# Kernel optimization log

Hardware: AMD Instinct MI355X
Metric: run time of the kernel (lower is better)

Reference implementation:

```python
import math
import jax, jax.numpy as jnp
from jax import lax

D_MODEL = 1024
BATCH = 4
SEQ = 4096
DEPTH = 2

GRID_W = 64
CTX_LEN = 256
HEAD_DIM = 64
ATTN_SCALE = HEAD_DIM ** -0.5
Q_BLOCK = 128
ROPE_BASE = 10000.0
ROPE_AXIS_DIM = HEAD_DIM // 2
ROPE_PAIRS_PER_AXIS = ROPE_AXIS_DIM // 2
EPS = 1e-6

POOL_WINDOWS = (2, 4, 8, 16)
POOL_GROUPS = len(POOL_WINDOWS)
POOL_WIDTH = D_MODEL // 2
POOL_GROUP_DIM = POOL_WIDTH // POOL_GROUPS

DIFF_HEADS = D_MODEL // 256
DIFF_WIDTH = DIFF_HEADS * 2 * HEAD_DIM

GQA_HEADS = D_MODEL // 128
GQA_KV_HEADS = GQA_HEADS // 4
GQA_GROUP = GQA_HEADS // GQA_KV_HEADS
GQA_WIDTH = GQA_HEADS * HEAD_DIM
GQA_KV_WIDTH = GQA_KV_HEADS * HEAD_DIM

N_BRANCH = 3
D_FF = 4 * D_MODEL

Q_SIDE_SPLITS = (POOL_WIDTH, POOL_WIDTH + DIFF_WIDTH, POOL_WIDTH + DIFF_WIDTH + GQA_WIDTH)
KV_OFF = POOL_WIDTH + DIFF_WIDTH + GQA_WIDTH + N_BRANCH * D_MODEL
KV_SPLITS = (DIFF_WIDTH, 2 * DIFF_WIDTH, 2 * DIFF_WIDTH + GQA_KV_WIDTH)
IN_WIDTH = KV_OFF + 2 * DIFF_WIDTH + 2 * GQA_KV_WIDTH


def _rms_norm(x, g):
    xf = x.astype(jnp.float32)
    y = xf * lax.rsqrt(jnp.mean(xf * xf, axis=-1, keepdims=True) + EPS)
    return (y * g.astype(jnp.float32)).astype(x.dtype)


def _modulate(h, shift, scale):
    return h * (1 + scale) + shift


def _rope_tables(rows):
    row = jnp.repeat(jnp.arange(rows), GRID_W).astype(jnp.float32)
    col = jnp.tile(jnp.arange(GRID_W), rows).astype(jnp.float32)
    inv = 1.0 / (ROPE_BASE ** (jnp.arange(ROPE_PAIRS_PER_AXIS, dtype=jnp.float32) * 2.0 / ROPE_AXIS_DIM))
    ang = jnp.concatenate([row[:, None] * inv, col[:, None] * inv], axis=-1)
    return jnp.cos(ang), jnp.sin(ang)


def _rope(x, cos, sin):
    xf = x.astype(jnp.float32).reshape(x.shape[:-1] + (HEAD_DIM // 2, 2))
    x0, x1 = xf[..., 0], xf[..., 1]
    out = jnp.stack([x0 * cos - x1 * sin, x0 * sin + x1 * cos], axis=-1)
    return out.reshape(x.shape).astype(x.dtype)


def _heads(x, n):
    b, l, w = x.shape
    return x.reshape(b, l, n, w // n).transpose(0, 2, 1, 3)


def _merge_heads(o):
    b, h, l, d = o.shape
    return o.transpose(0, 2, 1, 3).reshape(b, l, h * d)


def _probs(s):
    return jax.nn.softmax(s.astype(jnp.float32) * ATTN_SCALE, axis=-1)


def _sweep_query_blocks(block_fn, queries):
    n = queries[0].shape[-2]
    nb = n // Q_BLOCK

    def split(q):
        q = q.reshape(q.shape[:-2] + (nb, Q_BLOCK, q.shape[-1]))
        return jnp.moveaxis(q, -3, 0)

    out = lax.map(lambda blk: block_fn(*blk), tuple(split(q) for q in queries))
    out = jnp.moveaxis(out, 0, -3)
    return out.reshape(out.shape[:-3] + (n, out.shape[-1]))


def _pool_mixer(z, w_grp, scale):
    b, l, _ = z.shape
    zg = z.reshape(b, l, POOL_GROUPS, POOL_GROUP_DIM)
    zf = zg.astype(jnp.float32)
    cs = jnp.concatenate([jnp.zeros((b, 1, POOL_GROUPS, POOL_GROUP_DIM), jnp.float32),
                          jnp.cumsum(zf, axis=1)], axis=1)
    t = jnp.arange(l)
    means = []
    for g, w in enumerate(POOL_WINDOWS):
        lo = jnp.clip(t - w // 2, 0, l)
        hi = jnp.clip(t + w // 2, 0, l)
        cnt = (hi - lo).astype(jnp.float32)[None, :, None]
        means.append((cs[:, hi, g] - cs[:, lo, g]) / cnt)
    pooled = (jnp.stack(means, axis=2) - zf).astype(z.dtype)
    mixed = jnp.einsum('blgc,gcd->blgd', pooled, w_grp)
    return mixed.reshape(b, l, POOL_WIDTH) * scale


def _diff_lambda(lq1, lk1, lq2, lk2, lam_init):
    def e(a, b):
        return jnp.exp(jnp.sum(a.astype(jnp.float32) * b.astype(jnp.float32)))
    return e(lq1, lk1) - e(lq2, lk2) + lam_init


def _diff_attention(q1, q2, k1, k2, v, lam, sub_gain, lam_init):
    def block(a, b):
        p = (_probs(jnp.einsum('bhqd,bhkd->bhqk', a, k1))
             - lam * _probs(jnp.einsum('bhqd,bhkd->bhqk', b, k2)))
        return jnp.einsum('bhqk,bhkd->bhqd', p.astype(v.dtype), v)

    o = _sweep_query_blocks(block, (q1, q2))
    o = _rms_norm(o, sub_gain) * (1.0 - lam_init)
    return _merge_heads(o)


def _gq_attention(q, k, v):
    b, h, l, d = q.shape
    qg = q.reshape(b, GQA_KV_HEADS, GQA_GROUP, l, d)

    def block(a):
        p = _probs(jnp.einsum('bhgqd,bhkd->bhgqk', a, k))
        return jnp.einsum('bhgqk,bhkd->bhgqd', p.astype(v.dtype), v)

    o = _sweep_query_blocks(block, (qg,))
    return _merge_heads(o.reshape(b, h, l, d))


def _kv_heads(kv_part, k_gain, cos, sin):
    dk, dv, gk, gv = jnp.split(kv_part, KV_SPLITS, axis=-1)
    dk = _heads(dk, DIFF_HEADS)
    k1, k2 = dk[..., :HEAD_DIM], dk[..., HEAD_DIM:]
    dv = _heads(dv, DIFF_HEADS)
    gk = _rms_norm(_heads(gk, GQA_KV_HEADS), k_gain)
    gv = _heads(gv, GQA_KV_HEADS)
    if cos is not None:
        k1, k2, gk = _rope(k1, cos, sin), _rope(k2, cos, sin), _rope(gk, cos, sin)
    return (k1, k2, dv, gk, gv)


def _mix(q_part, keys, lp, lam, lam_init, cos, sin):
    pool_in, dq, gq, gates = jnp.split(q_part, Q_SIDE_SPLITS, axis=-1)
    k1, k2, dv, gk, gv = keys
    dq = _heads(dq, DIFF_HEADS)
    q1, q2 = dq[..., :HEAD_DIM], dq[..., HEAD_DIM:]
    gq = _rms_norm(_heads(gq, GQA_HEADS), lp['gqa_q_norm'])
    if cos is not None:
        q1, q2, gq = _rope(q1, cos, sin), _rope(q2, cos, sin), _rope(gq, cos, sin)
    pool_out = _pool_mixer(pool_in, lp['w_pool_grp'], lp['pool_scale'])
    diff_out = _diff_attention(q1, q2, k1, k2, dv, lam, lp['diff_subln'], lam_init)
    gqa_out = _gq_attention(gq, gk, gv)
    b, l, _ = gates.shape
    g = jax.nn.sigmoid(gates.reshape(b, l, N_BRANCH, D_MODEL))
    merged = (g[:, :, 0] * (pool_out @ lp['w_pool_out'])
              + g[:, :, 1] * (diff_out @ lp['w_diff_out'])
              + g[:, :, 2] * (gqa_out @ lp['w_gqa_out']))
    return merged @ lp['w_o']


def _mlp(h, w1, w2):
    return jnp.square(jax.nn.relu(h @ w1)) @ w2


def _layer(x, ctx, c, c_ctx, lp, lam_init, cos, sin, update_ctx):
    sh_a, sc_a, gt_a, sh_f, sc_f, gt_f = jnp.split(
        (jax.nn.silu(c) @ lp['w_mod'] + lp['b_mod'])[:, None, :], 6, axis=-1)
    csh_a, csc_a, cgt_a, csh_f, csc_f, cgt_f = jnp.split(
        jax.nn.silu(c_ctx) @ lp['w_mod'] + lp['b_mod'], 6, axis=-1)
    lam = _diff_lambda(lp['lambda_q1'], lp['lambda_k1'], lp['lambda_q2'], lp['lambda_k2'], lam_init)

    h_lat = _modulate(_rms_norm(x, lp['g_pre_mix']), sh_a, sc_a)
    h_ctx = _modulate(_rms_norm(ctx, lp['g_pre_mix']), csh_a, csc_a)

    p_lat = h_lat @ lp['w_in']
    p_ctx = h_ctx @ lp['w_in'] if update_ctx else h_ctx @ lp['w_in'][:, KV_OFF:]
    ctx_kv = _kv_heads(p_ctx[..., -(IN_WIDTH - KV_OFF):], lp['gqa_k_norm'], None, None)
    lat_kv = _kv_heads(p_lat[..., KV_OFF:], lp['gqa_k_norm'], cos, sin)
    keys = tuple(jnp.concatenate([kc, kl], axis=2) for kc, kl in zip(ctx_kv, lat_kv))

    y_lat = _mix(p_lat[..., :KV_OFF], keys, lp, lam, lam_init, cos, sin)
    x = x + gt_a * _rms_norm(y_lat, lp['g_post_mix'])
    hf = _modulate(_rms_norm(x, lp['g_pre_ffn']), sh_f, sc_f)
    x = x + gt_f * _rms_norm(_mlp(hf, lp['w_ff1'], lp['w_ff2']), lp['g_post_ffn'])

    if update_ctx:
        y_ctx = _mix(p_ctx[..., :KV_OFF], ctx_kv, lp, lam, lam_init, None, None)
        ctx = ctx + cgt_a * _rms_norm(y_ctx, lp['g_post_mix'])
        hc = _modulate(_rms_norm(ctx, lp['g_pre_ffn']), csh_f, csc_f)
        ctx = ctx + cgt_f * _rms_norm(_mlp(hc, lp['w_ff1'], lp['w_ff2']), lp['g_post_ffn'])
    return x, ctx


def setup_inputs(seed: int = 0) -> dict:
    key = jax.random.key(seed)
    ks = jax.random.split(key, 32)

    def nrm(k, shape, scale):
        return jax.random.normal(k, shape, jnp.float32) * scale

    def gain(k, shape):
        return 1.0 + 0.02 * jax.random.normal(k, shape, jnp.float32)

    return {
        'x': nrm(ks[0], (BATCH, SEQ, D_MODEL), 1.0),
        'c': nrm(ks[1], (BATCH, D_MODEL), 1.0),
        'ctx': nrm(ks[2], (BATCH, CTX_LEN, D_MODEL), 1.0),
        'c_ctx': nrm(ks[3], (D_MODEL,), 1.0),
        'w_mod': nrm(ks[4], (DEPTH, D_MODEL, 6 * D_MODEL), D_MODEL ** -0.5),
        'b_mod': nrm(ks[5], (DEPTH, 6 * D_MODEL), 0.01),
        'g_pre_mix': gain(ks[6], (DEPTH, D_MODEL)),
        'g_post_mix': gain(ks[7], (DEPTH, D_MODEL)),
        'g_pre_ffn': gain(ks[8], (DEPTH, D_MODEL)),
        'g_post_ffn': gain(ks[9], (DEPTH, D_MODEL)),
        'w_in': nrm(ks[10], (DEPTH, D_MODEL, IN_WIDTH), D_MODEL ** -0.5),
        'w_pool_grp': nrm(ks[11], (DEPTH, POOL_GROUPS, POOL_GROUP_DIM, POOL_GROUP_DIM), POOL_GROUP_DIM ** -0.5),
        'pool_scale': gain(ks[12], (DEPTH, POOL_WIDTH)),
        'lambda_q1': nrm(ks[13], (DEPTH, HEAD_DIM), 0.1),
        'lambda_k1': nrm(ks[14], (DEPTH, HEAD_DIM), 0.1),
        'lambda_q2': nrm(ks[15], (DEPTH, HEAD_DIM), 0.1),
        'lambda_k2': nrm(ks[16], (DEPTH, HEAD_DIM), 0.1),
        'diff_subln': gain(ks[17], (DEPTH, 2 * HEAD_DIM)),
        'gqa_q_norm': gain(ks[18], (DEPTH, HEAD_DIM)),
# ... rest of the reference not shown
```

## Files before the change

kernel.hip:

```cpp
#include <hip/hip_runtime.h>
#include <hip/hip_cooperative_groups.h>
#include <cstdio>
#include <cstdint>

namespace pg8 {
#define PG8_LAS __attribute__((address_space(3)))
typedef unsigned short bf16_t;
typedef short bf16x8 __attribute__((ext_vector_type(8)));
typedef float f32x4 __attribute__((ext_vector_type(4)));
typedef unsigned u32x4 __attribute__((ext_vector_type(4)));
constexpr int BM = 256, BK = 64, HALF = 128, HTB = HALF * BK * 2  , STAGE_BYTES = 8 * HTB, NXCD = 8, WGM = 8;

__host__ __device__ __forceinline__ int lds_byte(int r, int c) { const int st = (r >> 4) * 2 + (c >> 5), rr = r & 15, cc = c & 31, ob = rr * 64 + cc * 2; return st * 1024 + (ob ^ (((ob >> 9) & 1) << 5)); }
__host__ __device__ __forceinline__ void stage_rc(int b, int& R, int& C) { const int st = b / 1024, sb = b % 1024, swz = sb ^ (((sb >> 9) & 1) << 5); R = (st >> 1) * 16 + swz / 64; C = (st & 1) * 32 + (swz % 64) / 2; }
__host__ __device__ __forceinline__ int perm32(int rho) { const int n = rho >> 4, i = rho & 15; return 8 * (i >> 2) + 4 * n + (i & 3); }

struct Unit { const char* A; const char* B; int lda, ldb, nt, pm, pn, seg; };
struct Gemm { const bf16_t* A; const bf16_t* Bt; int M, N, K; };

struct StaticOrder {
    int nM, nN, nwg, G, c;
    __host__ __device__ __forceinline__ void init(int M, int N, int G_, int c_) { nM = M / BM; nN = N / BM; nwg = nM * nN; G = G_; c = c_; }
    __host__ __device__ __forceinline__ bool next(int i, Unit& u) const {
        const long L = (long)i * G + c; if (L >= nwg) return false;
// ... 330 lines not shown
    const lds_cptr vp_=vp0+sl_prev; \
    VRD(0); SBAR(); float sacc=(P0[0]+P0[1]); \
    GAPA(C0=__builtin_amdgcn_mfma_f32_32x32x16_bf16(kf[0],qr[0],negm,0,0,0), P0[2],P0[3],P0[4],P0[5],     pw0[0]=PKW(P0,0), pw0[1]=PKW(P0,2), pw0); \
    VRD(4); SBAR(); GAPA(C1=__builtin_amdgcn_mfma_f32_32x32x16_bf16(kf[1],qr[0],negm,0,0,0), P0[6],P0[7],P0[8],P0[9],     pw0[2]=PKW(P0,4), pw0[3]=PKW(P0,6), pw0); \
    VRD(1); SBAR(); GAPA(C0=__builtin_amdgcn_mfma_f32_32x32x16_bf16(kf[2],qr[1],C0,0,0,0),   P0[10],P0[11],P0[12],P0[13], pw1[0]=PKW(P0,8), pw1[1]=PKW(P0,10), pw1); \
    VRD(5); SBAR(); GAPA(C1=__builtin_amdgcn_mfma_f32_32x32x16_bf16(kf[3],qr[1],C1,0,0,0),   P0[14],P0[15],P1[0],P1[1],   pw1[2]=PKW(P0,12),pw1[3]=PKW(P0,14), pw1); \
    VRD(2); SBAR(); GAPA(C0=__builtin_amdgcn_mfma_f32_32x32x16_bf16(kf[4],qr[2],C0,0,0,0),   P1[2],P1[3],P1[4],P1[5],     pw2[0]=PKW(P1,0), pw2[1]=PKW(P1,2), pw2); \
    VRD(6); SBAR(); GAPA(C1=__builtin_amdgcn_mfma_f32_32x32x16_bf16(kf[5],qr[2],C1,0,0,0),   P1[6],P1[7],P1[8],P1[9],     pw2[2]=PKW(P1,4), pw2[3]=PKW(P1,6), pw2); \
    VRD(3); SBAR(); GAPA(C0=__builtin_amdgcn_mfma_f32_32x32x16_bf16(kf[6],qr[3],C0,0,0,0),   P1[10],P1[11],P1[12],P1[13], pw3[0]=PKW(P1,8), pw3[1]=PKW(P1,10), pw3); \
    VRD(7); SBAR(); GAPA(C1=__builtin_amdgcn_mfma_f32_32x32x16_bf16(kf[7],qr[3],C1,0,0,0),   P1[14],P1[15],0.f,0.f,       pw3[2]=PKW(P1,12),pw3[3]=PKW(P1,14), pw3); \
    l_reg+=sacc; \
    if(GK){DMA_K((t)+3,sl_cur);} if(GV){DMA_V((t)+1,sl_next);} \
    CMASK(C0,C1,t); \
    { float a=MX3(C0[0],C0[1],C1[0]),b=MX3(C0[2],C0[3],C1[1]); a=MX3(a,C1[2],C1[3]); \
      _Pragma("unroll") for(int r=4;r<16;r+=4){a=MX3(a,C0[r],C0[r+1]);b=MX3(b,C0[r+2],C0[r+3]);a=MX3(a,C1[r],C1[r+1]);b=MX3(b,C1[r+2],C1[r+3]);} \
      float rm=__builtin_fmaxf(a,b); { auto rr=__builtin_amdgcn_permlane32_swap(__float_as_uint(rm),__float_as_uint(rm),false,false); rm=__builtin_fmaxf(__uint_as_float(rr[0]),__uint_as_float(rr[1])); } \
      resc=false; \
      if(__builtin_expect(__any(rm>(float)THRL),0)){ const float dl=__builtin_fmaxf(rm,0.f); mhat+=dl; \
        _Pragma("unroll") for(int r=0;r<16;++r){C0[r]-=dl;C1[r]-=dl;} \
        _Pragma("unroll") for(int r=0;r<16;++r)negm[r]=-mhat; asm volatile("":"+v"(negm)); \
        const float f=__builtin_amdgcn_exp2f(-dl); l_reg*=f; if(hi==0)wsf[r32]=f; resc=true; } } \
    SBAR(); \
    GAPB(o[0]=__builtin_amdgcn_mfma_f32_32x32x16_bf16(PAF(0),VFR(0),o[0],0,0,0), C0,0); \
    GAPB(o[1]=__builtin_amdgcn_mfma_f32_32x32x16_bf16(PAF(0),VFR(4),o[1],0,0,0), C0,4); \
    KRD(GL,0); GAPB(o[0]=__builtin_amdgcn_mfma_f32_32x32x16_bf16(PAF(1),VFR(1),o[0],0,0,0), C0,8); \
    KRD(GL,1); GAPB(o[1]=__builtin_amdgcn_mfma_f32_32x32x16_bf16(PAF(1),VFR(5),o[1],0,0,0), C0,12); \
    KRD(GL,2); GAPB(o[0]=__builtin_amdgcn_mfma_f32_32x32x16_bf16(PAF(2),VFR(2),o[0],0,0,0), C1,0); \
    KRD(GL,3); GAPB(o[1]=__builtin_amdgcn_mfma_f32_32x32x16_bf16(PAF(2),VFR(6),o[1],0,0,0), C1,4); \
    GAPB(o[0]=__builtin_amdgcn_mfma_f32_32x32x16_bf16(PAF(3),VFR(3),o[0],0,0,0), C1,8); \
    GAPB(o[1]=__builtin_amdgcn_mfma_f32_32x32x16_bf16(PAF(3),VFR(7),o[1],0,0,0), C1,12); \
    }while(0)
  int t=1;
  #undef CMASK
  #define CMASK(P0,P1,t) do{}while(0)
  for(;t+5<NT;t+=2){
    STEP(pB0,pB1,pA0,pA1,t,true,true,true);     WAIT_BAR(2); RESC(); ROT();
    STEP(pA0,pA1,pB0,pB1,t+1,true,true,true);   WAIT_BAR(2); RESC(); ROT();
  }
  #undef CMASK
  #define CMASK(P0,P1,t) do{}while(0)
  #define ENDW(tt) do{ if((tt)+3<NT){WAIT_BAR(2);} else if((tt)+2<NT){WAIT_BAR(1);} else {WAIT_BAR(0);} }while(0)
  for(;t+1<NT;t+=2){
    STEP(pB0,pB1,pA0,pA1,t,(t+3<NT),(t+1<NT),(t+1<NT));       ENDW(t);   RESC(); ROT();
    STEP(pA0,pA1,pB0,pB1,t+1,(t+4<NT),(t+2<NT),(t+2<NT));     ENDW(t+1); RESC(); ROT();
  }
  STEP(pB0,pB1,pA0,pA1,NT-1,false,false,false); RESC();
  { float sacc=pB0[0]+pB0[1]; _Pragma("unroll") for(int r=2;r<16;++r)sacc+=pB0[r]; _Pragma("unroll") for(int r=0;r<16;++r)sacc+=pB1[r]; l_reg+=sacc;
    pw0=(u32x4){PKW(pB0,0),PKW(pB0,2),PKW(pB0,4),PKW(pB0,6)};pw1=(u32x4){PKW(pB0,8),PKW(pB0,10),PKW(pB0,12),PKW(pB0,14)};pw2=(u32x4){PKW(pB1,0),PKW(pB1,2),PKW(pB1,4),PKW(pB1,6)};pw3=(u32x4){PKW(pB1,8),PKW(pB1,10),PKW(pB1,12),PKW(pB1,14)};
    SBAR(); pv(o,vb0+sl_cur,PAF(0),PAF(1),PAF(2),PAF(3)); }
  #undef PKW
  #undef PAF
  #undef VFR
  #undef PIN
  #undef MX3
  #undef GAPA
  #undef GAPB
  #undef EX
  #undef VRD
  #undef KRD
  #undef STEP
  #undef ENDW
  {auto rr=__builtin_amdgcn_permlane32_swap(__float_as_uint(l_reg),__float_as_uint(l_reg),false,false);l_reg=__uint_as_float(rr[0])+__uint_as_float(rr[1]);}
  if(hi==0)wsf[32+r32]=l_reg;asm volatile("s_waitcnt lgkmcnt(0)":::"memory");
  float rli[16];
  #pragma unroll
  for(int r=0;r<16;++r)rli[r]=__builtin_amdgcn_rcpf(wsf[32+crow(r,hi)]);
  bf16*Ow=Ow0+(long)(wid*QBLK)*pos_;
  { bf16*stg=(bf16*)(shm+LDS_OST)+wid*2048;
    #pragma unroll
    for(int r=0;r<16;++r){const int orow=crow(r,hi);
      #pragma unroll
      for(int d0=0;d0<2;++d0)stg[orow*64+d0*32+r32]=__float2bfloat16(o[d0][r]*rli[r]);}
    asm volatile("s_waitcnt lgkmcnt(0)":::"memory");
    #pragma unroll
    for(int i=0;i<4;++i){const int row=i*8+(lane>>3),ch=lane&7; const u32x4 v=*(const u32x4*)(stg+row*64+ch*8); ATTN_STORE16(Ow+(long)row*pos_+ch*8,v);} }
  asm volatile("s_waitcnt lgkmcnt(0)\n\ts_barrier":::"memory");
  #undef DMA_K
  #undef DMA_V
  #undef CMASK
  #undef START
  #undef RESC
  #undef ROT
}
constexpr int ATTN_LDS_BYTES=LDS_BYTES;
#undef SBAR
#undef WAIT_BAR
}
struct Args { const float* in[26]; float* out; unsigned char* ws; };

template <int ACT  > struct EpiAct {
    static constexpr bool PERM = true, AFTER_DRAIN = false;
    bf16_t* O; int ldc;
    __device__ __forceinline__ void operator()(const pg8::f32x4 (&acc)[2][2][4][2], const pg8::Unit& u, int wr, int wc, int fr, int fq) const {
        const int row0 = u.pm * 256 + wr * 64 + fr, col0 = u.pn * 256 + wc * 32 + 8 * fq;
#pragma unroll
        for (int ai = 0; ai < 2; ++ai)
#pragma unroll
            for (int m = 0; m < 4; ++m) { bf16_t* rowp = O + (size_t)(row0 + ai * 128 + m * 16) * ldc + col0;
#pragma unroll
                for (int bj = 0; bj < 2; ++bj) { float v[8];
#pragma unroll
                    for (int i = 0; i < 4; ++i) { v[i] = acc[ai][bj][m][0][i]; v[4 + i] = acc[ai][bj][m][1][i]; }
#pragma unroll
                    for (int i = 0; i < 8; ++i) {
                        if (ACT == 1) v[i] = 1.f / (1.f + __expf(-v[i]));
                        if (ACT == 2) { const float r = fmaxf(v[i], 0.f); v[i] = r * r; } }
                    pg8::u32x4 w; w.x = pg8::cvt_pk_bf16(v[0], v[1]); w.y = pg8::cvt_pk_bf16(v[2], v[3]); w.z = pg8::cvt_pk_bf16(v[4], v[5]); w.w = pg8::cvt_pk_bf16(v[6], v[7]);
                    *(pg8::u32x4*)(rowp + bj * 128) = w; } }
    }
};
struct EpiF32 {
    static constexpr bool PERM = true, AFTER_DRAIN = false;
    float* O; int ldc;
    __device__ __forceinline__ void operator()(const pg8::f32x4 (&acc)[2][2][4][2], const pg8::Unit& u, int wr, int wc, int fr, int fq) const {
        const int row0 = u.pm * 256 + wr * 64 + fr, col0 = u.pn * 256 + wc * 32 + 8 * fq;
#pragma unroll
        for (int ai = 0; ai < 2; ++ai)
#pragma unroll
            for (int m = 0; m < 4; ++m) { float* rowp = O + (size_t)(row0 + ai * 128 + m * 16) * ldc + col0;
#pragma unroll
                for (int bj = 0; bj < 2; ++bj) { *(pg8::f32x4*)(rowp + bj * 128) = acc[ai][bj][m][0]; *(pg8::f32x4*)(rowp + bj * 128 + 4) = acc[ai][bj][m][1]; } }
    }
};
struct EpiBranch {
    static constexpr bool PERM = true, AFTER_DRAIN = false;
    bf16_t* GO; float* ACC; int mode;
    __device__ __forceinline__ void fin(const pg8::u32x4 g, const pg8::f32x4 a0, const pg8::f32x4 a1, pg8::f32x4 v0, pg8::f32x4 v1, size_t idx) const {
        v0[0] *= bflo(g.x); v0[1] *= bfhi(g.x); v0[2] *= bflo(g.y); v0[3] *= bfhi(g.y);
        v1[0] *= bflo(g.z); v1[1] *= bfhi(g.z); v1[2] *= bflo(g.w); v1[3] *= bfhi(g.w);
        if (mode > 0) { v0 += a0; v1 += a1; }
        if (mode < 2) { *(pg8::f32x4*)(ACC + idx) = v0; *(pg8::f32x4*)(ACC + idx + 4) = v1; }
        else { pg8::u32x4 w; w.x = pg8::cvt_pk_bf16(v0[0], v0[1]); w.y = pg8::cvt_pk_bf16(v0[2], v0[3]); w.z = pg8::cvt_pk_bf16(v1[0], v1[1]); w.w = pg8::cvt_pk_bf16(v1[2], v1[3]); *(pg8::u32x4*)(GO + idx) = w; }
    }
    __device__ __forceinline__ void operator()(const pg8::f32x4 (&acc)[2][2][4][2], const pg8::Unit& u, int wr, int wc, int fr, int fq) const {
        const int row0 = u.pm * 256 + wr * 64 + fr, col0 = u.pn * 256 + wc * 32 + 8 * fq;
#pragma unroll
        for (int ai = 0; ai < 2; ++ai)
#pragma unroll
            for (int bj = 0; bj < 2; ++bj)
#pragma unroll
                for (int mh = 0; mh < 4; mh += 2) {
                    const size_t ia = (size_t)(row0 + ai * 128 + mh * 16) * 1024 + col0 + bj * 128, ib = ia + (size_t)16 * 1024;
                    const pg8::u32x4 ga = *(const pg8::u32x4*)(GO + ia), gb = *(const pg8::u32x4*)(GO + ib);
                    pg8::f32x4 aa0 = {0.f, 0.f, 0.f, 0.f}, aa1 = aa0, ab0 = aa0, ab1 = aa0;
                    if (mode > 0) { aa0 = *(const pg8::f32x4*)(ACC + ia); aa1 = *(const pg8::f32x4*)(ACC + ia + 4); ab0 = *(const pg8::f32x4*)(ACC + ib); ab1 = *(const pg8::f32x4*)(ACC + ib + 4); }
                    fin(ga, aa0, aa1, acc[ai][bj][mh][0], acc[ai][bj][mh][1], ia);
                    fin(gb, ab0, ab1, acc[ai][bj][mh + 1][0], acc[ai][bj][mh + 1][1], ib);
                }
    }
};
struct EpiIn {
    static constexpr bool PERM = true, AFTER_DRAIN = false;
    unsigned char* ws;
    __device__ __forceinline__ void operator()(const pg8::f32x4 (&acc)[2][2][4][2], const pg8::Unit& u, int wr, int wc, int fr, int fq) const {
        const bool latent = u.pm < (ML / 256);
        const int cw = wc * 32 + 8 * fq;
        bf16_t* const poolin = (bf16_t*)(ws + WS_POOLIN); bf16_t* const qd = (bf16_t*)(ws + WS_QD); bf16_t* const qg = (bf16_t*)(ws + WS_QG); bf16_t* const kd = (bf16_t*)(ws + WS_KD);
        bf16_t* const vd = (bf16_t*)(ws + WS_VD); bf16_t* const kg = (bf16_t*)(ws + WS_KG); bf16_t* const vg = (bf16_t*)(ws + WS_VG); const float* const rope = (const float*)(ws + WS_ROPE);
#pragma unroll
        for (int bj = 0; bj < 2; ++bj) {
            const int cb = u.pn * 2 + bj;
            bf16_t* base; int pitch, coff; bool kvmap = false, dorope = false; float sc = 1.f;
            if (cb < 4) { base = poolin; pitch = 512; coff = cb * 128; }
            else if (cb < 8) { base = qd; pitch = 512; coff = (cb - 4) * 128; dorope = latent; sc = QC2; }
            else if (cb < 12) { base = qg; pitch = 512; coff = (cb - 8) * 128; }
            else if (cb < 16) { base = kd; pitch = 512; coff = (cb - 12) * 128; kvmap = true; dorope = latent; }
// ... 406 lines not shown
#ifndef REP_P3
#define REP_P3 1
#endif
#ifndef REP_P4
#define REP_P4 1
#endif
#ifndef REP_P5
#define REP_P5 1
#endif
#ifndef REP_P7
#define REP_P7 1
#endif
#ifndef REP_P8
#define REP_P8 1
#endif
#ifndef EXTRA_SYNCS
#define EXTRA_SYNCS 0
#endif
#define REPEAT(n) _Pragma("unroll 1") for (int rep_ = 0; rep_ < (n); ++rep_)
    for (int u = threadIdx.x; u < (LDS_BYTES - LDS_CTL) / 4; u += NTHR) ((LAS unsigned*)(lds + LDS_CTL))[u] = 0u;
    if (blockIdx.x == 0) for (int i = threadIdx.x; i < XCD_BAR_WORDS; i += NTHR) ((unsigned*)(ws + WS_BAR))[i] = 0u;
    __syncthreads();

    {
        FRESH_IDS(I);
        if (I.bx == 0 && I.tid == 0) {
            const float** tab = (const float**)(ws + WS_PTR);
#pragma unroll
            for (int i = 0; i < 26; ++i) tab[i] = a.in[i];
            tab[26] = a.out;
        }
        mod_gemv(a.in[1], a.in[3], a.in[4], a.in[5], (float*)(ws + WS_MOD), lds, I.tid, I.lane, I.wave, I.bx);
        WPtrs wp{a.in[10], a.in[11], a.in[12], a.in[20], a.in[21], a.in[22], a.in[23], a.in[24], a.in[25]};
        convert_weights(wp, 0, ws, lds, I.gw, I.NGW, I.wave, I.lane, I.gtid, I.NTH);
        if (I.bx == I.G - 1) { float* ropet = (float*)(ws + WS_ROPE);
            for (int i = I.tid; i < 1024; i += NTHR) { const int pos = i >> 4, j = i & 15; const float inv = 1.0f / powf(10000.0f, (float)j * 2.0f / 32.0f); const float ang = (float)pos * inv;
                ropet[2 * i] = cosf(ang); ropet[2 * i + 1] = sinf(ang); } }
    }
    GSYNC_CG();
#ifdef EXTRA_CG
    for (int e_ = 0; e_ < EXTRA_CG; ++e_) GSYNC_CG();
#endif
    (void)xcd_barrier_post((unsigned*)(ws + WS_BAR), (volatile LAS unsigned*)(lds + LDS_BARST));
    for (int e_ = 0; e_ < EXTRA_SYNCS; ++e_) GSYNC();
    {
        FRESH_IDS(I);
        float* modv = (float*)(ws + WS_MOD);
        norm_phase(MA, PTAB(0), PTAB(2), (float*)PTAB(26), (float*)(ws + WS_CTX), nullptr, nullptr, 0, nullptr, 0, nullptr, (bf16*)(ws + WS_H), PTAB(6), modv, 0, 1, I.gw, I.NGW, I.lane);
    }
    GSYNC();

#pragma unroll 1
    for (int l = 0; l < 2; ++l) {
        REPEAT(REP_P1) {
        {
            FRESH_IDS(I);
            const float* ropet = (const float*)(ws + WS_ROPE);
            SchedG S; S.init(ws + WS_H, ws + W_IN, MA, N1, 1024, I.G, I.bx);
            EpiIn E{ws};
            pg8::gemm_phase<EpiIn, SchedG, true, true>(lds, S, E);
        }
        {
            asm volatile("s_waitcnt vmcnt(0)" ::: "memory"); __syncthreads(); __builtin_amdgcn_fence(__ATOMIC_ACQUIRE, "agent"); asm volatile("s_waitcnt vmcnt(0)" ::: "memory");
            FRESH_IDS(I);
            const float* ropet = (const float*)(ws + WS_ROPE);
            const float* kn = PTAB(19) + l * 64;
            pg8::StaticOrder S; S.init(MA, N1, I.G, I.bx);
            pg8::Unit u;
            for (int i = 0; S.next(i, u); ++i) {
                const bool latent = u.pm < (ML / 256);
                if (u.pn == 10) {
                    const int hh = I.tid & 1, rl = I.tid >> 1, row = u.pm * 256 + rl;
                    head_norm_fix((bf16_t*)(ws + WS_KG) + (size_t)kvrow_of(row) * 128 + hh * 64, kn, latent, row & 4095, 1.0f, ropet);
                }
            }
        }
        GSYNC();
        }
        REPEAT(REP_P2) {
        {
            FRESH_IDS(I);
            const bool last = (l == 1); const int M2 = last ? ML : MA;
            pool_phase(M2, (const bf16*)(ws + WS_POOLIN), (bf16*)(ws + WS_POOLED), I.gtid, I.NTH);
            const int total = 1536 + (last ? 0 : 96);
            for (int i = 0;; ++i) {
                const int L = i * I.G + I.vcu; if (L >= total) break;
                int b, r, m0, NT;
                if (L < 1536) { const int qb = L & 15, pair = L >> 4; b = pair / 24; r = pair % 24; m0 = b * SEQL + qb * 256; NT = LKV / 64; }
                else { const int L2 = L - 1536; b = L2 / 24; r = L2 % 24; m0 = ML + b * CTXL; NT = CTXL / 64; }
                const attn_body::bf16 *Q, *K, *V; attn_body::bf16* O; int pq, pk, pv, po; const float* qgain = nullptr; int qt0 = -1;
                if (r < 16) { const int hd = r >> 2, qs = (r >> 1) & 1, vh = r & 1;
                    Q = (const attn_body::bf16*)(ws + WS_QD) + (size_t)m0 * 512 + hd * 128 + qs * 64; pq = 512;
                    K = (const attn_body::bf16*)(ws + WS_KD) + (size_t)(b * LKV) * 512 + hd * 128 + qs * 64; pk = 512;
                    V = (const attn_body::bf16*)(ws + WS_VD) + (size_t)(b * LKV) * 512 + hd * 128 + vh * 64; pv = 512;
                    O = (attn_body::bf16*)(ws + WS_OD) + (size_t)m0 * 1024 + hd * 256 + qs * 128 + vh * 64; po = 1024; }
                else { const int h = r - 16;
                    Q = (const attn_body::bf16*)(ws + WS_QG) + (size_t)m0 * 512 + h * 64; pq = 512;
                    K = (const attn_body::bf16*)(ws + WS_KG) + (size_t)(b * LKV) * 128 + (h >> 2) * 64; pk = 128;
                    V = (const attn_body::bf16*)(ws + WS_VG) + (size_t)(b * LKV) * 128 + (h >> 2) * 64; pv = 128;
                    O = (attn_body::bf16*)(ws + WS_GQAO) + (size_t)m0 * 512 + h * 64; po = 512; qgain = PTAB(18) + l * 64; qt0 = (L < 1536) ? (m0 & 4095) : -1; }
#ifndef NO_ATTN
                attn_body::attn_unit<8>(Q, pq, K, pk, V, pv, O, po, NT, (char*)lds_raw, qgain, (const float*)(ws + WS_ROPE), qt0);
#endif
            }
        }
        GSYNC();
        }
        REPEAT(REP_P3) {
        {
            FRESH_IDS(I);
            const bool last = (l == 1); const int M2 = last ? ML : MA; const float lam_init = last ? 0.35550906759f : 0.2f;
            const float *lq1 = PTAB(13) + l * 64, *lk1 = PTAB(14) + l * 64, *lq2 = PTAB(15) + l * 64, *lk2 = PTAB(16) + l * 64;
            float d1 = 0.f, d2 = 0.f;
            for (int i = 0; i < 64; ++i) { d1 += lq1[i] * lk1[i]; d2 += lq2[i] * lk2[i]; }
            const float lam = expf(d1) - expf(d2) + lam_init;
            diff_combine_phase(M2, (const bf16*)(ws + WS_OD), (bf16*)(ws + WS_DIFFO), PTAB(17) + l * 128, lam, lam_init, I.gtid, I.NTH);
            SchedG S; S.init(ws + WS_POOLED, ws + W_POOL, M2, 512, 512, I.G, I.bx);
            EpiAct<0> E{(bf16_t*)(ws + WS_POOLO), 512};
            pg8::gemm_phase<EpiAct<0>, SchedG, true, true>(lds, S, E);
        }
        GSYNC();
        }
        REPEAT(REP_P4) {
        { FRESH_IDS(I); const int M2 = (l == 1) ? ML : MA;
          EpiP4 E{(bf16_t*)(ws + WS_MERGED), (float*)(ws + WS_ACC), ws};
          if (l == 0) { SchedP4C S; S.init(ws, I.G, I.bx); pg8::gemm_phase<EpiP4, SchedP4C, true, true>(lds, S, E); }
          else { SchedP4 S; S.init(ws, M2, I.G, I.bx); pg8::gemm_phase<EpiP4, SchedP4, true, true>(lds, S, E); } }
        GSYNC();
        }
        REPEAT(REP_P5) {
        {
            FRESH_IDS(I); const int M2 = (l == 1) ? ML : MA;
            EpiP5 E{(float*)(ws + WS_Y), (float*)(ws + WS_YP)};
            if (l == 0) { SchedP5C S; S.init(ws, I.G, I.bx); pg8::gemm_phase<EpiP5, SchedP5C, true, true>(lds, S, E); }
            else { SchedG S; S.init(ws + WS_MERGED, ws + W_O, M2, 1024, 1024, I.G, I.bx); pg8::gemm_phase<EpiP5, SchedG, true, true>(lds, S, E); }
        }
        GSYNC();
        }
        {
            FRESH_IDS(I); const int M2 = (l == 1) ? ML : MA;
            const float* modl = (const float*)(ws + WS_MOD) + l * 5 * NMOD; float* outp = (float*)PTAB(26); float* ctxx = (float*)(ws + WS_CTX);
            norm_phase(M2, outp, ctxx, outp, ctxx, (const float*)(ws + WS_Y), l == 0 ? (const float*)(ws + WS_YP) : nullptr, 2, modl, 2, PTAB(7) + l * 1024, (bf16*)(ws + WS_HF), PTAB(8) + l * 1024, modl, 3, 4, I.gw, I.NGW, I.lane);
        }
        GSYNC();
        REPEAT(REP_P7) {
        {
            FRESH_IDS(I); const int M2 = (l == 1) ? ML : MA;
            SchedG S; S.init(ws + WS_HF, ws + W_1, M2, DFF, 1024, I.G, I.bx);
            EpiAct<2> E{(bf16_t*)(ws + WS_U), DFF};
            pg8::gemm_phase<EpiAct<2>, SchedG, true, true>(lds, S, E);
        }
        GSYNC();
        }
        REPEAT(REP_P8) {
        {
            FRESH_IDS(I);
            EpiP8 E{(float*)(ws + WS_Z), (float*)(ws + WS_ZP)};
            if (l == 0) { SchedP8C S; S.init(ws, I.G, I.bx); pg8::gemm_phase<EpiP8, SchedP8C, true, true>(lds, S, E); }
            else { SchedG S; S.init(ws + WS_U, ws + W_2, ML, 1024, DFF, I.G, I.bx); pg8::gemm_phase<EpiP8, SchedG, true, true>(lds, S, E); }
        }
        GSYNC();
        }
        {
            FRESH_IDS(I);
            const float* modl = (const float*)(ws + WS_MOD) + l * 5 * NMOD; float* outp = (float*)PTAB(26); float* ctxx = (float*)(ws + WS_CTX);
            if (l == 0) {
                WPtrs wp{PTAB(10), PTAB(11), PTAB(12), PTAB(20), PTAB(21), PTAB(22), PTAB(23), PTAB(24), PTAB(25)};
                convert_weights(wp, 1, ws, lds, I.gw, I.NGW, I.wave, I.lane, I.gtid, I.NTH);
                norm_phase(MA, outp, ctxx, outp, ctxx, (const float*)(ws + WS_Z), (const float*)(ws + WS_ZP), 3, modl, 5, PTAB(9) + l * 1024, (bf16*)(ws + WS_H), PTAB(6) + 1024, modl + 5 * NMOD, 0, 1, I.gw, I.NGW, I.lane);
            } else {
                norm_phase(ML, outp, ctxx, outp, ctxx, (const float*)(ws + WS_Z), nullptr, 0, modl, 5, PTAB(9) + l * 1024, nullptr, nullptr, nullptr, 0, 0, I.gw, I.NGW, I.lane);
            }
        }
        if (l == 0) GSYNC();
    }
#undef GSYNC
}

extern "C" void kernel_launch(void* const* d_in, const int* in_sizes, int n_in, void* d_out, int out_size, void* d_ws, size_t ws_size, hipStream_t stream) {
    static int grid = 0;
    if (grid == 0) {
        if (n_in != 26 || out_size != ML * DMODEL || ws_size < WS_TOTAL) { fprintf(stderr, "kernel_launch: unexpected shapes (n_in %d out %d ws %zu)\n", n_in, out_size, ws_size); grid = -1; return; }
        int dev = 0, cus = 0, per_cu = 0;
        if (hipGetDevice(&dev) != hipSuccess || hipDeviceGetAttribute(&cus, hipDeviceAttributeMultiprocessorCount, dev) != hipSuccess) { grid = -1; return; }
        if (hipFuncSetAttribute((const void*)mk_fwd, hipFuncAttributeMaxDynamicSharedMemorySize, LDS_BYTES) != hipSuccess) { fprintf(stderr, "kernel_launch: hipFuncSetAttribute failed\n"); grid = -1; return; }
        if (hipOccupancyMaxActiveBlocksPerMultiprocessor(&per_cu, (const void*)mk_fwd, NTHR, LDS_BYTES) != hipSuccess || per_cu < 1) per_cu = 1;
// ... 12 lines not shown
```

Before: 2.763 ms.

## Fuse differential-attention V halves into one 128-wide PV attention unit

Adds an attention variant that processes both 64-wide V halves of a differential-attention head in one unit, sharing the QK^T and softmax work instead of recomputing them per V half. Diff-attention work units drop from 16 to 8 per batch-tile, so the total number of units falls. The cost is more accumulator registers (four output tiles), larger LDS use for V and staging, and fewer, longer units that may balance less evenly across the grid.

```diff
diff --git a/kernel.hip b/kernel.hip
--- a/kernel.hip
+++ b/kernel.hip
@@ -436,6 +436,169 @@
   #undef RESC
   #undef ROT
 }
+constexpr int L128_WS=LDS_V+NSLOT*16384, L128_OST=L128_WS+NW*64*4, LDS_BYTES128=L128_OST+NW*4096;
+template<int THRL> __device__ __forceinline__ void attn_unit128(const bf16*Qw0,int pqs,const bf16*__restrict__ Kh,int pks,const bf16*__restrict__ Vh,int pvs,bf16*Ow0,int pos_,const int NT,char*shm,const float*qgain,const float*rtab,const int qt0){
+  int tid_l=threadIdx.x; asm volatile("":"+v"(tid_l)); const int tid=tid_l,lane=tid&63,r32=lane&31,hi=lane>>5; const int wid=__builtin_amdgcn_readfirstlane(tid>>6);
+  const bf16*Qw=Qw0+(long)(wid*QBLK)*pqs;
+  const unsigned lds0=(unsigned)(uintptr_t)shm;
+  float*wsf=(float*)(shm+L128_WS)+wid*64;
+  const bf16*ksrc=Kh+(long)lane*pks+wid*8;
+  const bf16*vsrc=Vh+(long)(16*(wid&3)+(lane>>2))*pvs+(wid>>2)*32+(lane&3)*8;
+  const unsigned kdst=lds0+LDS_K+wid*1024, vdst=lds0+LDS_V+wid*1024;
+  #define DMA_K(t,slot) glds16(ksrc+(long)(t)*KVBLK*pks,(unsigned)__builtin_amdgcn_readfirstlane(kdst+(slot)))
+  #define DMA_V(t,slot) do{ glds16(vsrc+(long)(t)*KVBLK*pvs,(unsigned)__builtin_amdgcn_readfirstlane(vdst+2*(slot))); glds16(vsrc+64+(long)(t)*KVBLK*pvs,(unsigned)__builtin_amdgcn_readfirstlane(vdst+2*(slot)+8192)); }while(0)
+  const int vb0=(int)(lds0+LDS_V)+((lane>>4)&1)*32+(lane&3)*8+(4*hi+((lane&15)>>2))*64;
+  const char*Kbase=shm+LDS_K; bf16x8 kf[8];
+  const lds_cptr shm3=(lds_cptr)shm; const lds_cptr kp0=shm3+LDS_K+hi*1024+r32*16; const lds_cptr vp0=shm3+LDS_V+((lane>>4)&1)*32+(lane&3)*8+(4*hi+((lane&15)>>2))*64;
+  DMA_K(0,0);DMA_V(0,0);DMA_K(1,SLOTB);
+  bf16x8 qr[4];
+  #pragma unroll
+  for(int d0=0;d0<4;++d0)qr[d0]=*reinterpret_cast<const bf16x8*>(&Qw[(long)r32*pqs+d0*16+hi*8]);
+  if(qgain){
+    float f[4][8]; float ss=0.f;
+    #pragma unroll
+    for(int d0=0;d0<4;++d0){
+      #pragma unroll
+      for(int i=0;i<8;++i){ f[d0][i]=__builtin_bit_cast(float,((unsigned)(unsigned short)qr[d0][i])<<16); ss+=f[d0][i]*f[d0][i]; } }
+    { auto rr=__builtin_amdgcn_permlane32_swap(__float_as_uint(ss),__float_as_uint(ss),false,false); ss=__uint_as_float(rr[0])+__uint_as_float(rr[1]); }
+    const float rstd=1.0f/sqrtf(ss*(1.f/64.f)+1e-6f);
+    #pragma unroll
+    for(int d0=0;d0<4;++d0){ const int dd=d0*16+hi*8;
+      #pragma unroll
+      for(int i=0;i<8;++i) f[d0][i]*=rstd*qgain[dd+i];
+      if(qt0>=0) rope8(f[d0],rtab,dd,qt0+wid*QBLK+r32);
+      u32x4 w; w.x=pk2(f[d0][0]*C2,f[d0][1]*C2); w.y=pk2(f[d0][2]*C2,f[d0][3]*C2); w.z=pk2(f[d0][4]*C2,f[d0][5]*C2); w.w=pk2(f[d0][6]*C2,f[d0][7]*C2);
+      qr[d0]=__builtin_bit_cast(bf16x8,w); }
+  }
+  float mhat=0.f,l_reg=0.f;f32x16 o[4];o[0]=f32x16{};o[1]=f32x16{};o[2]=f32x16{};o[3]=f32x16{};
+  #define CMASK(P0,P1,t) do{}while(0)
+  bool resc=false;
+  #define START(P0,P1) do{ const float rm=rowmax(P0,P1); resc=false; mhat=rm; \
+    _Pragma("unroll") for(int r=0;r<16;++r)P0[r]=__builtin_amdgcn_exp2f(fsub_s(P0[r],mhat)); }while(0)
+  #define RESC() do{ if(resc){ asm volatile("s_waitcnt lgkmcnt(0)":::"memory"); \
+      _Pragma("unroll") for(int d_=0;d_<4;++d_) _Pragma("unroll") for(int r=0;r<16;++r)o[d_][r]*=wsf[crow(r,hi)]; } }while(0)
+  f32x16 pA0,pA1,pB0,pB1;
+  int sl_prev=0,sl_cur=0,sl_next=SLOTB;
+  #define ROT() do{sl_prev=sl_cur;sl_cur=sl_next;sl_next=(sl_next==(NSLOT-1)*SLOTB)?0:sl_next+SLOTB;}while(0)
+  DMA_K(2,2*SLOTB);
+  WAIT_BAR(4);
+  qkt(pA0,pA1,Kbase,qr,f32x16{},r32,hi);asm volatile("s_nop 15\n\ts_nop 7":"+v"(pA0),"+v"(pA1));CMASK(pA0,pA1,0);
+  START(pA0,pA1);
+  _Pragma("unroll") for(int r=0;r<16;++r)pA1[r]=__builtin_amdgcn_exp2f(fsub_s(pA1[r],mhat));
+  WAIT_BAR(0);
+  DMA_K(3,0);DMA_V(1,SLOTB);
+  ROT();
+  kload8(kf,kp0+sl_cur);
+  WAIT_BAR(3);
+  s16x4 vlo[4],vhi[4]; u32x4 pw0,pw1,pw2,pw3;
+  #define PKW(P,B) cvtpk_s(P[B],P[B+1])
+  #define PAF(k) __builtin_bit_cast(bf16x8,pw##k)
+  #define VFR(i) (bf16x8){vlo[i][0],vlo[i][1],vlo[i][2],vlo[i][3],vhi[i][0],vhi[i][1],vhi[i][2],vhi[i][3]}
+  #define PIN(x) asm volatile("":"+v"(x))
+  #define MX3(a,b,c) __builtin_fmaxf(__builtin_fmaxf((a),(b)),(c))
+  #define GAPA(MF,A0,A1,A2,A3,W0,W1,PW) do{ MF; sacc+=A0; sacc+=A1; sacc+=A2; sacc+=A3; PIN(sacc); W0; W1; PIN(PW); SBAR(); }while(0)
+  #define EX(v) __builtin_amdgcn_exp2f(v)
+  #define GAPB2(MF,RD,X,B) do{ MF; RD; X[B]=EX(fsub_s(X[B],mhat)); X[B+1]=EX(fsub_s(X[B+1],mhat)); PIN(X); SBAR(); }while(0)
+  #define NORD do{}while(0)
+  #define VRDS(s) do{ vlo[(s)&3]=vtr(vp_+(((s)>>3)*8192+((s)&1)*4096+(((s)&7)>>1)*1024)); vhi[(s)&3]=vtr(vp_+(((s)>>3)*8192+((s)&1)*4096+(((s)&7)>>1)*1024+512)); }while(0)
+  #define VFRS(s) (bf16x8){vlo[(s)&3][0],vlo[(s)&3][1],vlo[(s)&3][2],vlo[(s)&3][3],vhi[(s)&3][0],vhi[(s)&3][1],vhi[(s)&3][2],vhi[(s)&3][3]}
+  #define KRD(G,j) do{ if(G){ kload2(kf,kp0+sl_next,j); SBAR(); } }while(0)
+  #define MFQ(a,b,c) __builtin_amdgcn_mfma_f32_32x32x16_bf16(a,b,c,0,0,0)
+  #define STEP(C0,C1,P0,P1,t,GK,GV,GL) do{ SBAR(); \
+    const lds_cptr vp_=vp0+2*sl_prev; \
+    VRDS(0); SBAR(); float sacc=(P0[0]+P0[1]); \
+    GAPA(C0=MFQ(kf[0],qr[0],f32x16{}), P0[2],P0[3],P0[4],P0[5],     pw0[0]=PKW(P0,0), pw0[1]=PKW(P0,2), pw0); \
+    VRDS(1); SBAR(); GAPA(C1=MFQ(kf[1],qr[0],f32x16{}), P0[6],P0[7],P0[8],P0[9],     pw0[2]=PKW(P0,4), pw0[3]=PKW(P0,6), pw0); \
+    VRDS(2); SBAR(); GAPA(C0=MFQ(kf[2],qr[1],C0),   P0[10],P0[11],P0[12],P0[13], pw1[0]=PKW(P0,8), pw1[1]=PKW(P0,10), pw1); \
+    VRDS(3); SBAR(); GAPA(C1=MFQ(kf[3],qr[1],C1),   P0[14],P0[15],P1[0],P1[1],   pw1[2]=PKW(P0,12),pw1[3]=PKW(P0,14), pw1); \
+    GAPA(C0=MFQ(kf[4],qr[2],C0),   P1[2],P1[3],P1[4],P1[5],     pw2[0]=PKW(P1,0), pw2[1]=PKW(P1,2), pw2); \
+    GAPA(C1=MFQ(kf[5],qr[2],C1),   P1[6],P1[7],P1[8],P1[9],     pw2[2]=PKW(P1,4), pw2[3]=PKW(P1,6), pw2); \
+    GAPA(C0=MFQ(kf[6],qr[3],C0),   P1[10],P1[11],P1[12],P1[13], pw3[0]=PKW(P1,8), pw3[1]=PKW(P1,10), pw3); \
+    GAPA(C1=MFQ(kf[7],qr[3],C1),   P1[14],P1[15],0.f,0.f,       pw3[2]=PKW(P1,12),pw3[3]=PKW(P1,14), pw3); \
+    l_reg+=sacc; \
+    if(GK){DMA_K((t)+3,sl_cur);} if(GV){DMA_V((t)+1,sl_next);} \
+    { float a=MX3(C0[0],C0[1],C1[0]),b=MX3(C0[2],C0[3],C1[1]); a=MX3(a,C1[2],C1[3]); \
+      _Pragma("unroll") for(int r=4;r<16;r+=4){a=MX3(a,C0[r],C0[r+1]);b=MX3(b,C0[r+2],C0[r+3]);a=MX3(a,C1[r],C1[r+1]);b=MX3(b,C1[r+2],C1[r+3]);} \
+      float rm=__builtin_fmaxf(a,b); { auto rr=__builtin_amdgcn_permlane32_swap(__float_as_uint(rm),__float_as_uint(rm),false,false); rm=__builtin_fmaxf(__uint_as_float(rr[0]),__uint_as_float(rr[1])); } \
+      const float rel=rm-mhat; resc=false; \
+      if(__builtin_expect(__any(rel>(float)THRL),0)){ const float dl=__builtin_fmaxf(rel,0.f); mhat+=dl; \
+        const float f=__builtin_amdgcn_exp2f(-dl); l_reg*=f; if(hi==0)wsf[r32]=f; resc=true; } } \
+    SBAR(); \
+    GAPB2(o[0]=MFQ(PAF(0),VFRS(0),o[0]), VRDS(4), C0,0); \
+    GAPB2(o[1]=MFQ(PAF(0),VFRS(1),o[1]), VRDS(5), C0,2); \
+    KRD(GL,0); GAPB2(o[0]=MFQ(PAF(1),VFRS(2),o[0]), VRDS(6), C0,4); \
+    KRD(GL,1); GAPB2(o[1]=MFQ(PAF(1),VFRS(3),o[1]), VRDS(7), C0,6); \
+    KRD(GL,2); GAPB2(o[0]=MFQ(PAF(2),VFRS(4),o[0]), VRDS(8), C0,8); \
+    KRD(GL,3); GAPB2(o[1]=MFQ(PAF(2),VFRS(5),o[1]), VRDS(9), C0,10); \
+    GAPB2(o[0]=MFQ(PAF(3),VFRS(6),o[0]), VRDS(10), C0,12); \
+    GAPB2(o[1]=MFQ(PAF(3),VFRS(7),o[1]), VRDS(11), C0,14); \
+    GAPB2(o[2]=MFQ(PAF(0),VFRS(8),o[2]), VRDS(12), C1,0); \
+    GAPB2(o[3]=MFQ(PAF(0),VFRS(9),o[3]), VRDS(13), C1,2); \
+    GAPB2(o[2]=MFQ(PAF(1),VFRS(10),o[2]), VRDS(14), C1,4); \
+    GAPB2(o[3]=MFQ(PAF(1),VFRS(11),o[3]), VRDS(15), C1,6); \
+    GAPB2(o[2]=MFQ(PAF(2),VFRS(12),o[2]), NORD, C1,8); \
+    GAPB2(o[3]=MFQ(PAF(2),VFRS(13),o[3]), NORD, C1,10); \
+    GAPB2(o[2]=MFQ(PAF(3),VFRS(14),o[2]), NORD, C1,12); \
+    GAPB2(o[3]=MFQ(PAF(3),VFRS(15),o[3]), NORD, C1,14); \
+    }while(0)
+  int t=1;
+  #undef CMASK
+  #define CMASK(P0,P1,t) do{}while(0)
+  for(;t+5<NT;t+=2){
+    STEP(pB0,pB1,pA0,pA1,t,true,true,true);     WAIT_BAR(3); RESC(); ROT();
+    STEP(pA0,pA1,pB0,pB1,t+1,true,true,true);   WAIT_BAR(3); RESC(); ROT();
+  }
+  #undef CMASK
+  #define CMASK(P0,P1,t) do{}while(0)
+  #define ENDW(tt) do{ if((tt)+3<NT){WAIT_BAR(3);} else if((tt)+2<NT){WAIT_BAR(2);} else {WAIT_BAR(0);} }while(0)
+  for(;t+1<NT;t+=2){
+    STEP(pB0,pB1,pA0,pA1,t,(t+3<NT),(t+1<NT),(t+1<NT));       ENDW(t);   RESC(); ROT();
+    STEP(pA0,pA1,pB0,pB1,t+1,(t+4<NT),(t+2<NT),(t+2<NT));     ENDW(t+1); RESC(); ROT();
+  }
+  STEP(pB0,pB1,pA0,pA1,NT-1,false,false,false); RESC();
+  { float sacc=pB0[0]+pB0[1]; _Pragma("unroll") for(int r=2;r<16;++r)sacc+=pB0[r]; _Pragma("unroll") for(int r=0;r<16;++r)sacc+=pB1[r]; l_reg+=sacc;
+    pw0=(u32x4){PKW(pB0,0),PKW(pB0,2),PKW(pB0,4),PKW(pB0,6)};pw1=(u32x4){PKW(pB0,8),PKW(pB0,10),PKW(pB0,12),PKW(pB0,14)};pw2=(u32x4){PKW(pB1,0),PKW(pB1,2),PKW(pB1,4),PKW(pB1,6)};pw3=(u32x4){PKW(pB1,8),PKW(pB1,10),PKW(pB1,12),PKW(pB1,14)};
+    SBAR(); pv(o,vb0+2*sl_cur,PAF(0),PAF(1),PAF(2),PAF(3)); pv(o+2,vb0+2*sl_cur+8192,PAF(0),PAF(1),PAF(2),PAF(3)); }
+  #undef PKW
+  #undef PAF
+  #undef VFR
+  #undef VFRS
+  #undef VRDS
+  #undef GAPB2
+  #undef NORD
+  #undef MFQ
+  #undef PIN
+  #undef MX3
+  #undef GAPA
+  #undef EX
+  #undef KRD
+  #undef STEP
+  #undef ENDW
+  {auto rr=__builtin_amdgcn_permlane32_swap(__float_as_uint(l_reg),__float_as_uint(l_reg),false,false);l_reg=__uint_as_float(rr[0])+__uint_as_float(rr[1]);}
+  if(hi==0)wsf[32+r32]=l_reg;asm volatile("s_waitcnt lgkmcnt(0)":::"memory");
+  float rli[16];
+  #pragma unroll
+  for(int r=0;r<16;++r)rli[r]=__builtin_amdgcn_rcpf(wsf[32+crow(r,hi)]);
+  bf16*Ow=Ow0+(long)(wid*QBLK)*pos_;
+  { bf16*stg=(bf16*)(shm+L128_OST)+wid*2048;
+    #pragma unroll
+    for(int h=0;h<2;++h){
+      #pragma unroll
+      for(int r=0;r<16;++r){const int orow=crow(r,hi);
+        #pragma unroll
+        for(int d0=0;d0<2;++d0)stg[orow*64+d0*32+r32]=__float2bfloat16(o[2*h+d0][r]*rli[r]);}
+      asm volatile("s_waitcnt lgkmcnt(0)":::"memory");
+      #pragma unroll
+      for(int i=0;i<4;++i){const int row=i*8+(lane>>3),ch=lane&7; const u32x4 v=*(const u32x4*)(stg+row*64+ch*8); ATTN_STORE16(Ow+(long)row*pos_+h*64+ch*8,v);}
+      asm volatile("s_waitcnt lgkmcnt(0)":::"memory"); } }
+  asm volatile("s_waitcnt lgkmcnt(0)\n\ts_barrier":::"memory");
+  #undef DMA_K
+  #undef DMA_V
+  #undef CMASK
+  #undef START
+  #undef RESC
+  #undef ROT
+}
 constexpr int ATTN_LDS_BYTES=LDS_BYTES;
 #undef SBAR
 #undef WAIT_BAR
@@ -1008,26 +1171,29 @@
             FRESH_IDS(I);
             const bool last = (l == 1); const int M2 = last ? ML : MA;
             pool_phase(M2, (const bf16*)(ws + WS_POOLIN), (bf16*)(ws + WS_POOLED), I.gtid, I.NTH);
-            const int total = 1536 + (last ? 0 : 96);
+            const int total = 1024 + (last ? 0 : 64);
             for (int i = 0;; ++i) {
-                const int L = i * I.G + I.vcu; if (L >= total) break;
-                int b, r, m0, NT;
-                if (L < 1536) { const int qb = L & 15, pair = L >> 4; b = pair / 24; r = pair % 24; m0 = b * SEQL + qb * 256; NT = LKV / 64; }
-                else { const int L2 = L - 1536; b = L2 / 24; r = L2 % 24; m0 = ML + b * CTXL; NT = CTXL / 64; }
-                const attn_body::bf16 *Q, *K, *V; attn_body::bf16* O; int pq, pk, pv, po; const float* qgain = nullptr; int qt0 = -1;
-                if (r < 16) { const int hd = r >> 2, qs = (r >> 1) & 1, vh = r & 1;
-                    Q = (const attn_body::bf16*)(ws + WS_QD) + (size_t)m0 * 512 + hd * 128 + qs * 64; pq = 512;
-                    K = (const attn_body::bf16*)(ws + WS_KD) + (size_t)(b * LKV) * 512 + hd * 128 + qs * 64; pk = 512;
-                    V = (const attn_body::bf16*)(ws + WS_VD) + (size_t)(b * LKV) * 512 + hd * 128 + vh * 64; pv = 512;
-                    O = (attn_body::bf16*)(ws + WS_OD) + (size_t)m0 * 1024 + hd * 256 + qs * 128 + vh * 64; po = 1024; }
-                else { const int h = r - 16;
-                    Q = (const attn_body::bf16*)(ws + WS_QG) + (size_t)m0 * 512 + h * 64; pq = 512;
-                    K = (const attn_body::bf16*)(ws + WS_KG) + (size_t)(b * LKV) * 128 + (h >> 2) * 64; pk = 128;
-                    V = (const attn_body::bf16*)(ws + WS_VG) + (size_t)(b * LKV) * 128 + (h >> 2) * 64; pv = 128;
-                    O = (attn_body::bf16*)(ws + WS_GQAO) + (size_t)m0 * 512 + h * 64; po = 512; qgain = PTAB(18) + l * 64; qt0 = (L < 1536) ? (m0 & 4095) : -1; }
+                const int U = i * I.G + I.vcu; if (U >= total) break;
+                int b, r, m0, NT; bool lat;
+                if (U < 1024) { const int idx = U & 511, qb = idx & 15, f = idx >> 4; b = f >> 3; r = (f & 7) + (U >= 512 ? 8 : 0); m0 = b * SEQL + qb * 256; NT = LKV / 64; lat = true; }
+                else { const int U2 = U - 1024; b = U2 >> 4; r = U2 & 15; m0 = ML + b * CTXL; NT = CTXL / 64; lat = false; }
+                if (r < 8) { const int hd = r >> 1, qs = r & 1;
+                    const attn_body::bf16* Q = (const attn_body::bf16*)(ws + WS_QD) + (size_t)m0 * 512 + hd * 128 + qs * 64;
+                    const attn_body::bf16* K = (const attn_body::bf16*)(ws + WS_KD) + (size_t)(b * LKV) * 512 + hd * 128 + qs * 64;
+                    const attn_body::bf16* V = (const attn_body::bf16*)(ws + WS_VD) + (size_t)(b * LKV) * 512 + hd * 128;
+                    attn_body::bf16* O = (attn_body::bf16*)(ws + WS_OD) + (size_t)m0 * 1024 + hd * 256 + qs * 128;
 #ifndef NO_ATTN
-                attn_body::attn_unit<8>(Q, pq, K, pk, V, pv, O, po, NT, (char*)lds_raw, qgain, (const float*)(ws + WS_ROPE), qt0);
+                    attn_body::attn_unit128<8>(Q, 512, K, 512, V, 512, O, 1024, NT, (char*)lds_raw, nullptr, nullptr, -1);
 #endif
+                } else { const int h = r - 8;
+                    const attn_body::bf16* Q = (const attn_body::bf16*)(ws + WS_QG) + (size_t)m0 * 512 + h * 64;
+                    const attn_body::bf16* K = (const attn_body::bf16*)(ws + WS_KG) + (size_t)(b * LKV) * 128 + (h >> 2) * 64;
+                    const attn_body::bf16* V = (const attn_body::bf16*)(ws + WS_VG) + (size_t)(b * LKV) * 128 + (h >> 2) * 64;
+                    attn_body::bf16* O = (attn_body::bf16*)(ws + WS_GQAO) + (size_t)m0 * 512 + h * 64;
+#ifndef NO_ATTN
+                    attn_body::attn_unit<8>(Q, 512, K, 128, V, 128, O, 512, NT, (char*)lds_raw, PTAB(18) + l * 64, (const float*)(ws + WS_ROPE), lat ? (m0 & 4095) : -1);
+#endif
+                }
             }
         }
         GSYNC();
```

After: 2.572 ms. -6.9%, faster.
